# Kernel tuning notes

Measured on AMD Instinct MI355X. Metric: run time of the kernel, lower is better.

## Reference

```python
"""Bidirectional hybrid encoder trunk: DEPTH post-norm (DeepNorm) layers.

Each layer:
  z = x @ w_in  (single combined input projection, columns partitioned into
      [attention q | k | v | RG-LRU input | RG-LRU gelu gate | merge gate attn | merge gate rnn])
  branch A: banded-block sliding-window GQA (|i-j| <= 128) with partial rotary
            (first quarter of head dims, theta 5e5) and a learned per-head sink logit
  branch B: bidirectional RG-LRU (Griffin recurrent block): per-direction short
            width-4 depthwise conv (causal forward / anti-causal backward) and
            per-direction RG-LRU, directions summed, times gelu gate branch
  merge   : m = sigmoid(g_a) * (A @ w_proj_attn) + sigmoid(g_r) * (B @ w_proj_rnn)
  x <- LN(alpha * x + m @ w_out)
  channel mixer: GeGLU MLP with centred width-3 depthwise conv on the gate branch
  per-layer embedding: sigmoid(x @ w_ple_gate) * (p[i] @ w_ple)
  x <- LN(alpha * x + ffn(x) + ple)

Inputs: x (BATCH, SEQ, D_MODEL), p (DEPTH, BATCH, SEQ, 256), weights stacked over DEPTH.
Output: (BATCH, SEQ, D_MODEL).
"""
import jax, jax.numpy as jnp
from jax import lax
import numpy as np

D_MODEL = 1024
BATCH = 8
SEQ = 2048
DEPTH = 4

N_HEADS = 8
N_KV_HEADS = 2
HEAD_DIM = 128
Q_GROUP = N_HEADS // N_KV_HEADS
WINDOW = 128
BLOCK = 128
ROPE_THETA = 500000.0
ROPE_DIM = HEAD_DIM // 4
D_RNN = D_MODEL
N_RNN_BLOCKS = 4
RNN_BLOCK_W = D_RNN // N_RNN_BLOCKS
RNN_CONV_W = 4
RG_C = 8.0
D_FF = 3 * D_MODEL
FFN_CONV_W = 3
D_PLE = 256
LN_EPS = 1e-5
DN_ALPHA = (2 * DEPTH) ** 0.25
DN_BETA = (8 * DEPTH) ** -0.25

Q_WIDTH = N_HEADS * HEAD_DIM
KV_WIDTH = N_KV_HEADS * HEAD_DIM
IN_SIZES = (Q_WIDTH, KV_WIDTH, KV_WIDTH, D_RNN, D_RNN, D_MODEL, D_MODEL)
D_IN = sum(IN_SIZES)


def layer_norm(x, g, b):
    xf = x.astype(jnp.float32)
    mu = jnp.mean(xf, axis=-1, keepdims=True)
    var = jnp.mean(jnp.square(xf - mu), axis=-1, keepdims=True)
    y = (xf - mu) * lax.rsqrt(var + LN_EPS) * g.astype(jnp.float32) + b.astype(jnp.float32)
    return y.astype(x.dtype)


def rope_tables(seq_len, dtype):
    pos = jnp.arange(seq_len, dtype=jnp.float32)
    inv = ROPE_THETA ** (-jnp.arange(0, ROPE_DIM, 2, dtype=jnp.float32) / ROPE_DIM)
    ang = pos[:, None] * inv[None, :]
    return jnp.cos(ang).astype(dtype), jnp.sin(ang).astype(dtype)


def partial_rope(x, cos, sin):
    half = ROPE_DIM // 2
    x1, x2, rest = x[..., :half], x[..., half:ROPE_DIM], x[..., ROPE_DIM:]
    c = cos[None, :, None, :]
    s = sin[None, :, None, :]
    return jnp.concatenate([x1 * c - x2 * s, x2 * c + x1 * s, rest], axis=-1)


def band_blocks(t):
    bsz, s = t.shape[:2]
    nb = s // BLOCK
    tp = jnp.pad(t, ((0, 0), (BLOCK, BLOCK), (0, 0), (0, 0)))
    tb = tp.reshape(bsz, nb + 2, BLOCK, *t.shape[2:])
    return jnp.concatenate([tb[:, :-2], tb[:, 1:-1], tb[:, 2:]], axis=2)


def local_attention(q, k, v, sink):
    bsz, s = q.shape[:2]
    nb = s // BLOCK
    qb = q.reshape(bsz, nb, BLOCK, N_KV_HEADS, Q_GROUP, HEAD_DIM)
    kb = band_blocks(k)
    vb = band_blocks(v)
    logits = jnp.einsum('bnqhgd,bnkhd->bnhgqk', qb, kb,
                        preferred_element_type=jnp.float32) * (HEAD_DIM ** -0.5)
    qi = jnp.arange(BLOCK)[:, None]
    kj = jnp.arange(3 * BLOCK)[None, :]
    band = jnp.abs(kj - BLOCK - qi) <= WINDOW
    kpos = jnp.arange(nb)[:, None] * BLOCK - BLOCK + jnp.arange(3 * BLOCK)[None, :]
    in_range = (kpos >= 0) & (kpos < s)
    valid = band[None] & in_range[:, None, :]
    logits = jnp.where(valid[None, :, None, None], logits, -1e30)
    sink_col = jnp.broadcast_to(
        sink.astype(jnp.float32).reshape(1, 1, N_KV_HEADS, Q_GROUP, 1, 1),
        logits.shape[:-1] + (1,))
    probs = jax.nn.softmax(jnp.concatenate([logits, sink_col], axis=-1), axis=-1)[..., :-1]
    out = jnp.einsum('bnhgqk,bnkhd->bnqhgd', probs.astype(v.dtype), vb)
    return out.reshape(bsz, s, Q_WIDTH)


def directional_conv(x, w, b, reverse):
    kw = w.shape[0]
    s = x.shape[1]
    if reverse:
        xp = jnp.pad(x, ((0, 0), (0, kw - 1), (0, 0)))
        y = sum(w[k] * xp[:, k:k + s] for k in range(kw))
    else:
        xp = jnp.pad(x, ((0, 0), (kw - 1, 0), (0, 0)))
        y = sum(w[k] * xp[:, kw - 1 - k:kw - 1 - k + s] for k in range(kw))
    return y + b


def centred_conv(x, w, b):
    kw = w.shape[0]
    s = x.shape[1]
    pad = (kw - 1) // 2
    xp = jnp.pad(x, ((0, 0), (pad, pad), (0, 0)))
    return sum(w[k] * xp[:, k:k + s] for k in range(kw)) + b


def rg_lru(x, w_a, b_a, w_x, b_x, lam, reverse):
    bsz, s, c = x.shape
    xb = x.reshape(bsz, s, N_RNN_BLOCKS, RNN_BLOCK_W)
    gate_a = jax.nn.sigmoid(jnp.einsum('bsnc,ncd->bsnd', xb, w_a).reshape(bsz, s, c) + b_a)
    gate_x = jax.nn.sigmoid(jnp.einsum('bsnc,ncd->bsnd', xb, w_x).reshape(bsz, s, c) + b_x)
    log_a = -RG_C * gate_a.astype(jnp.float32) * jax.nn.softplus(-lam.astype(jnp.float32))
    a = jnp.exp(log_a)
    mult = jnp.sqrt(-jnp.expm1(2.0 * log_a))
    start = jnp.arange(s) == (s - 1 if reverse else 0)
    mult = jnp.where(start[None, :, None], 1.0, mult)
    u = x.astype(jnp.float32) * gate_x.astype(jnp.float32) * mult

    def combine(left, right):
        a_l, b_l = left
        a_r, b_r = right
        return a_l * a_r, a_r * b_l + b_r

    _, h = lax.associative_scan(combine, (a, u), reverse=reverse, axis=1)
    return h.astype(x.dtype)


def setup_inputs(seed: int = 0) -> dict:
    key = jax.random.key(seed)
    ks = jax.random.split(key, 32)
    f32 = jnp.float32
    L = DEPTH

    def nrm(k, shape, scale):
        return jax.random.normal(k, shape, f32) * scale

    rad = jax.random.uniform(ks[10], (L, 2, D_RNN), f32, 0.9, 0.999)
    return {
        "x": jax.random.normal(ks[0], (BATCH, SEQ, D_MODEL), f32),
        "p": jax.random.normal(ks[1], (DEPTH, BATCH, SEQ, D_PLE), f32),
        "ln_in_g": 1.0 + nrm(ks[2], (D_MODEL,), 0.02),
        "ln_in_b": nrm(ks[3], (D_MODEL,), 0.02),
        "w_in": nrm(ks[4], (L, D_MODEL, D_IN), D_MODEL ** -0.5),
        "attn_sink": nrm(ks[5], (L, N_HEADS), 0.5),
        "rnn_conv_w": nrm(ks[6], (L, 2, RNN_CONV_W, D_RNN), RNN_CONV_W ** -0.5),
        "rnn_conv_b": nrm(ks[7], (L, 2, D_RNN), 0.02),
        "rg_w_a": nrm(ks[8], (L, 2, N_RNN_BLOCKS, RNN_BLOCK_W, RNN_BLOCK_W), RNN_BLOCK_W ** -0.5),
        "rg_b_a": nrm(ks[9], (L, 2, D_RNN), 0.02),
        "rg_w_x": nrm(ks[11], (L, 2, N_RNN_BLOCKS, RNN_BLOCK_W, RNN_BLOCK_W), RNN_BLOCK_W ** -0.5),
        "rg_b_x": nrm(ks[12], (L, 2, D_RNN), 0.02),
        "rg_lambda": jnp.log(rad) - jnp.log1p(-rad),
        "w_proj_attn": nrm(ks[13], (L, Q_WIDTH, D_MODEL), Q_WIDTH ** -0.5),
        "w_proj_rnn": nrm(ks[14], (L, D_RNN, D_MODEL), D_RNN ** -0.5),
        "w_out": nrm(ks[15], (L, D_MODEL, D_MODEL), DN_BETA * D_MODEL ** -0.5),
        "ln1_g": 1.0 + nrm(ks[16], (L, D_MODEL), 0.02),
        "ln1_b": nrm(ks[17], (L, D_MODEL), 0.02),
        "w_up": nrm(ks[18], (L, D_MODEL, 2 * D_FF), D_MODEL ** -0.5),
        "ffn_conv_w": nrm(ks[19], (L, FFN_CONV_W, D_FF), FFN_CONV_W ** -0.5),
        "ffn_conv_b": nrm(ks[20], (L, D_FF), 0.02),
        "w_down": nrm(ks[21], (L, D_FF, D_MODEL), DN_BETA * D_FF ** -0.5),
        "w_ple": nrm(ks[22], (L, D_PLE, D_MODEL), DN_BETA * D_PLE ** -0.5),
        "w_ple_gate": nrm(ks[23], (L, D_MODEL, D_MODEL), D_MODEL ** -0.5),
        "ln2_g": 1.0 + nrm(ks[24], (L, D_MODEL), 0.02),
        "ln2_b": nrm(ks[25], (L, D_MODEL), 0.02),
    }


def reference(x, p, ln_in_g, ln_in_b, w_in, attn_sink, rnn_conv_w, rnn_conv_b,
              rg_w_a, rg_b_a, rg_w_x, rg_b_x, rg_lambda, w_proj_attn, w_proj_rnn,
              w_out, ln1_g, ln1_b, w_up, ffn_conv_w, ffn_conv_b, w_down,
              w_ple, w_ple_gate, ln2_g, ln2_b):
    bsz, s, _ = x.shape
    cos, sin = rope_tables(s, x.dtype)
    split_points = np.cumsum(IN_SIZES)[:-1].tolist()
    h = layer_norm(x, ln_in_g, ln_in_b)
    for i in range(DEPTH):
        z = h @ w_in[i]
        q, k, v, xr, yr, ga, gr = jnp.split(z, split_points, axis=-1)
        q = partial_rope(q.reshape(bsz, s, N_HEADS, HEAD_DIM), cos, sin)
        k = partial_rope(k.reshape(bsz, s, N_KV_HEADS, HEAD_DIM), cos, sin)
        v = v.reshape(bsz, s, N_KV_HEADS, HEAD_DIM)
        attn = local_attention(q, k, v, attn_sink[i])

        xf = directional_conv(xr, rnn_conv_w[i, 0], rnn_conv_b[i, 0], False)
        xb = directional_conv(xr, rnn_conv_w[i, 1], rnn_conv_b[i, 1], True)
        hr = (rg_lru(xf, rg_w_a[i, 0], rg_b_a[i, 0], rg_w_x[i, 0], rg_b_x[i, 0], rg_lambda[i, 0], False)
              + rg_lru(xb, rg_w_a[i, 1], rg_b_a[i, 1], rg_w_x[i, 1], rg_b_x[i, 1], rg_lambda[i, 1], True))
        rnn = hr * jax.nn.gelu(yr)

        merged = (jax.nn.sigmoid(ga) * (attn @ w_proj_attn[i])
                  + jax.nn.sigmoid(gr) * (rnn @ w_proj_rnn[i]))
        h = layer_norm(DN_ALPHA * h + merged @ w_out[i], ln1_g[i], ln1_b[i])

        gate, val = jnp.split(h @ w_up[i], 2, axis=-1)
        gate = centred_conv(gate, ffn_conv_w[i], ffn_conv_b[i])
        ffn = (jax.nn.gelu(gate) * val) @ w_down[i]
        ple = jax.nn.sigmoid(h @ w_ple_gate[i]) * (p[i] @ w_ple[i])
        h = layer_norm(DN_ALPHA * h + ffn + ple, ln2_g[i], ln2_b[i])
    return h
```

## Files before the change

### kernel.hip

```cpp
#include <hip/hip_runtime.h>
#include <hip/hip_cooperative_groups.h>
#include <cstdio>
#include <cstdint>
namespace cg = cooperative_groups;

#define LAS __attribute__((address_space(3)))
#define DI __device__ __forceinline__
typedef unsigned short bf16;
typedef short bf16x8 __attribute__((ext_vector_type(8)));
typedef float f32x4 __attribute__((ext_vector_type(4)));
typedef float f32x16 __attribute__((ext_vector_type(16)));
typedef unsigned u32x4 __attribute__((ext_vector_type(4)));
typedef unsigned u32x2 __attribute__((ext_vector_type(2)));
typedef __bf16 bf16x2_t __attribute__((ext_vector_type(2)));
typedef float f32x2_t __attribute__((ext_vector_type(2)));

constexpr int BATCH = 8, SEQ = 2048, D = 1024, DEPTH = 4, M = BATCH * SEQ;
constexpr int NH = 8, NKV = 2, HD = 128, DIN = 5632, DFF = 3072, DPLE = 256;
constexpr float LN_EPS = 1e-5f;
constexpr float DN_ALPHA = 1.6817928305074290f;
constexpr float LOG2E = 1.4426950408889634f;
constexpr float QSCALE = 0.08838834764831845f * LOG2E;

constexpr size_t MiB = 1u << 20;
// ... 84 lines not shown
#define PG8_MMA(ai, bj, At, Bt) do { __builtin_amdgcn_s_setprio(1); _Pragma("unroll") for (int m = 0; m < 4; ++m) _Pragma("unroll") for (int n = 0; n < 2; ++n) _Pragma("unroll") for (int k = 0; k < 2; ++k) \
        acc[ai][bj][m][n] = __builtin_amdgcn_mfma_f32_16x16x32_bf16(Bt[n][k], At[m][k], acc[ai][bj][m][n], 0, 0, 0); __builtin_amdgcn_s_setprio(0); } while (0)
#define PG8_WAIT_V(n) asm volatile("s_waitcnt vmcnt(" #n ")" ::: "memory")
#define PG8_WAIT_L(n) asm volatile("s_waitcnt lgkmcnt(" #n ")" ::: "memory")
#define PG8_BAR __builtin_amdgcn_s_barrier()
#define PG8_SCHED __builtin_amdgcn_sched_barrier(0)
    PG8_SCHED;
    Unit cur, nxt; int ui = 0;
    if (!S.next(0, cur)) return;
    f32x4 acc[2][2][4][2];
#pragma unroll
    for (int a = 0; a < 2; ++a)
#pragma unroll
        for (int b = 0; b < 2; ++b)
#pragma unroll
            for (int m = 0; m < 4; ++m)
#pragma unroll
                for (int n = 0; n < 2; ++n) acc[a][b][m][n] = (f32x4){0.f, 0.f, 0.f, 0.f};
    bf16x8 At[4][2], B0[2][2], B1[2][2];
    const char* cA = S.A(cur); const char* cB = S.B(cur);
    PG8_STAGE(PG8_SB(0, 0), cB, voffB); PG8_STAGE(PG8_SB(0, 1), cB + hstepB, voffB); PG8_STAGE(PG8_SA(0, 0), cA, voffA); PG8_STAGE(PG8_SA(0, 1), cA + hstepA, voffA);
    if (wr == 1) PG8_BAR;
    PG8_WAIT_V(2); PG8_BAR;
    PG8_STAGE(PG8_SB(1, 0), cB + kstep, voffB); PG8_STAGE(PG8_SA(1, 0), cA + kstep, voffA); PG8_STAGE(PG8_SB(1, 1), cB + hstepB + kstep, voffB);
    PG8_WAIT_V(6); PG8_BAR;
    for (;;) {
        const bool has_next = S.next(ui + 1, nxt);
        const char* nA = has_next ? S.A(nxt) : cA; const char* nB = has_next ? S.B(nxt) : cB;
#pragma unroll 1
        for (int t = 0; t < nt; t += 2) {
            const bool last = (t == nt - 2);
            const char* a1 = cA + (size_t)(t + 1) * kstep;
            const char* a2 = last ? nA : cA + (size_t)(t + 2) * kstep; const char* b2 = last ? nB : cB + (size_t)(t + 2) * kstep;
            const char* a3 = a2 + kstep; const char* b3 = b2 + kstep;
            PG8_LDB(B0, 0, 0); PG8_LDB(B1, 0, 1); PG8_SCHED; PG8_LDA(At, 0, 0); PG8_STAGE(PG8_SA(1, 1), a1 + hstepA, voffA);
            PG8_WAIT_V(8); PG8_WAIT_L(0); PG8_BAR; PG8_MMA(0, 0, At, B0); PG8_MMA(0, 1, At, B1); PG8_BAR; PG8_SCHED;
            PG8_LDA(At, 0, 1); PG8_STAGE(PG8_SB(0, 0), b2, voffB); PG8_STAGE(PG8_SB(0, 1), b2 + hstepB, voffB); PG8_STAGE(PG8_SA(0, 0), a2, voffA);
            PG8_WAIT_V(8); PG8_WAIT_L(0); PG8_BAR; PG8_MMA(1, 0, At, B0); PG8_MMA(1, 1, At, B1); PG8_BAR; PG8_SCHED;
            PG8_LDB(B0, 1, 0); PG8_LDB(B1, 1, 1); PG8_SCHED; PG8_LDA(At, 1, 0); PG8_STAGE(PG8_SA(0, 1), a2 + hstepA, voffA);
            PG8_WAIT_V(8); PG8_WAIT_L(0); PG8_BAR; PG8_MMA(0, 0, At, B0); PG8_MMA(0, 1, At, B1); PG8_BAR; PG8_SCHED;
            PG8_LDA(At, 1, 1); PG8_STAGE(PG8_SB(1, 0), b3, voffB); PG8_STAGE(PG8_SB(1, 1), b3 + hstepB, voffB); PG8_STAGE(PG8_SA(1, 0), a3, voffA);
            PG8_WAIT_V(8); PG8_WAIT_L(0); PG8_BAR; PG8_MMA(1, 0, At, B0); PG8_MMA(1, 1, At, B1); PG8_BAR; PG8_SCHED;
        }
        if (wr == 0) PG8_BAR;
        if constexpr (!Epi::AFTER_DRAIN) E(acc, cur, wr, wc, fr, fq);
        if (!has_next) break;
#pragma unroll
        for (int a = 0; a < 2; ++a)
#pragma unroll
            for (int b = 0; b < 2; ++b)
#pragma unroll
                for (int m = 0; m < 4; ++m)
#pragma unroll
                    for (int n = 0; n < 2; ++n) acc[a][b][m][n] = (f32x4){0.f, 0.f, 0.f, 0.f};
        cur = nxt; cA = nA; cB = nB; ++ui;
        if (wr == 1) PG8_BAR;
    }
    PG8_WAIT_V(0);
    PG8_BAR;
    PG8_SCHED;
    if constexpr (Epi::AFTER_DRAIN) E.fused(acc, cur, wr, wc, fr, fq, lds, tid);
#undef PG8_SA
#undef PG8_SB
#undef PG8_STAGE
#undef PG8_LDA
#undef PG8_LDB
#undef PG8_MMA
#undef PG8_WAIT_V
#undef PG8_WAIT_L
#undef PG8_BAR
#undef PG8_SCHED
}
}
using pg8::Unit;
typedef f32x4 AccT[2][2][4][2];
#define EPI_ARGS const f32x4 (&acc)[2][2][4][2], const Unit& u, int wr, int wc, int fr, int fq
#define EPI_FOR_ROWS _Pragma("unroll") for (int ai = 0; ai < 2; ++ai) _Pragma("unroll") for (int m = 0; m < 4; ++m)
#define EPI_ROW (u.pm * 256 + ai * 128 + wr * 64 + m * 16 + fr)
#define EPI_V8(bj) { acc[ai][bj][m][0][0], acc[ai][bj][m][0][1], acc[ai][bj][m][0][2], acc[ai][bj][m][0][3], acc[ai][bj][m][1][0], acc[ai][bj][m][1][1], acc[ai][bj][m][1][2], acc[ai][bj][m][1][3] }

struct EpiIn {
    static constexpr bool AFTER_DRAIN = false;
    bf16* Z; const float* rope; int lite;
    DI void operator()(EPI_ARGS) const {
        if (lite == 2) return;
        const int pn = u.pn; size_t base; int ldc, colt, mode;
        if (pn < 4) { base = Z_Q; ldc = 1024; colt = pn * 256; mode = 0; }
        else if (pn == 4) { base = Z_K; ldc = 256; colt = 0; mode = 0; }
        else if (pn == 5) { base = Z_V; ldc = 256; colt = 0; mode = 1; }
        else { const int arr = (pn - 6) >> 2; base = (size_t)M * (1536 + 1024 * arr); ldc = 1024; colt = ((pn - 6) & 3) * 256; mode = arr <= 1 ? 1 : 3; }
        if (lite == 1) mode = 1;
        const float qs = pn < 4 ? QSCALE : 1.f;
        const bool rope_w = (mode == 0) && (wc == 0);
        EPI_FOR_ROWS {
            const int row = EPI_ROW;
            bf16* rowp = Z + base + (size_t)row * ldc + colt + wc * 32 + 8 * fq;
            f32x4 cs[4];
            if (rope_w) { const f32x4* rp = (const f32x4*)(rope + ((row & (SEQ - 1)) * 16 + 8 * (fq & 1)) * 2);
#pragma unroll
                for (int i = 0; i < 4; ++i) cs[i] = rp[i]; }
#pragma unroll
            for (int bj = 0; bj < 2; ++bj) {
                float v[8] = EPI_V8(bj);
                if (mode == 0) {
                    if (rope_w) {
#pragma unroll
                        for (int e = 0; e < 8; ++e) { const float pr = shx(v[e], 32, fq * 16 + fr); const float cc = cs[e >> 1][(e & 1) * 2], ss = cs[e >> 1][(e & 1) * 2 + 1];
                            v[e] = v[e] * cc + (fq < 2 ? -pr * ss : pr * ss); }
                    }
#pragma unroll
                    for (int e = 0; e < 8; ++e) v[e] *= qs;
                } else if (mode == 2) {
#pragma unroll
                    for (int e = 0; e < 8; ++e) v[e] = gelu_t(v[e]);
                } else if (mode == 3) {
#pragma unroll
                    for (int e = 0; e < 8; ++e) v[e] = sigm(v[e]);
                }
                *(u32x4*)(rowp + bj * 128) = pack8(v);
            }
        }
    }
};
struct EpiGate {
    static constexpr bool AFTER_DRAIN = false;
    const bf16* XFB; bf16* LA; bf16* U; const float* b_a; const float* b_x; const float* lam;
    DI void operator()(EPI_ARGS) const {
        const int dir = u.g >> 2, blk = u.g & 3;
        const int ch0 = blk * 256 + u.pn * 128 + wc * 32 + 8 * fq;
        float ba[8], bx[8], cl[8];
#pragma unroll
        for (int e = 0; e < 8; ++e) { ba[e] = -LOG2E * b_a[dir * 1024 + ch0 + e]; bx[e] = -LOG2E * b_x[dir * 1024 + ch0 + e];
            const float l = lam[dir * 1024 + ch0 + e]; cl[e] = -8.f * __builtin_amdgcn_logf(1.f + __builtin_amdgcn_exp2f(-LOG2E * l)); }
        u32x4 xw[2][4];
        EPI_FOR_ROWS xw[ai][m] = *(const u32x4*)(XFB + ((size_t)dir * M + EPI_ROW) * 1024 + ch0);
        EPI_FOR_ROWS {
            const int row = EPI_ROW;
            const size_t off = ((size_t)dir * M + row) * 1024 + ch0;
            float x[8]; unpack8(xw[ai][m], x);
            const float va[8] = EPI_V8(0); const float vx[8] = EPI_V8(1);
            float la[8], uu[8];
#pragma unroll
            for (int e = 0; e < 8; ++e) {
                const float ea = 1.f + __builtin_amdgcn_exp2f(fminf(-LOG2E * va[e] + ba[e], 60.f)), ex = 1.f + __builtin_amdgcn_exp2f(fminf(-LOG2E * vx[e] + bx[e], 60.f));
                const float r = __builtin_amdgcn_rcpf(ea * ex);
                la[e] = (r * ex) * cl[e]; uu[e] = x[e] * (r * ea); }
            *(u32x4*)(LA + off) = pack8(la); *(u32x4*)(U + off) = pack8(uu);
            __builtin_amdgcn_sched_barrier(0);
        }
    }
};
enum { EP_PA = 0, EP_PR, EP_PLE1, EP_PLE2 };
template <int MODE> struct EpiX {
    static constexpr bool AFTER_DRAIN = false;
    bf16* Tb;
    float* TR;
    const bf16* S;
    bf16* O;
    struct RowIn { u32x4 t[2]; f32x4 r[2][2]; u32x4 s[2]; };
    DI void load(RowIn& in, size_t off0) const {
#pragma unroll
        for (int bj = 0; bj < 2; ++bj) { const size_t off = off0 + bj * 128;
            if constexpr (MODE == EP_PA || MODE == EP_PR) in.s[bj] = *(const u32x4*)(S + off);
            if constexpr (MODE == EP_PR || MODE == EP_PLE2) in.t[bj] = *(const u32x4*)(Tb + off);
            if constexpr (MODE == EP_PLE2) { in.r[bj][0] = *(const f32x4*)(TR + off); in.r[bj][1] = *(const f32x4*)(TR + off + 4); } }
    }
    DI void operator()(EPI_ARGS) const {
        const size_t base = (size_t)(u.pm * 256 + wr * 64 + fr) * 1024 + u.pn * 256 + wc * 32 + 8 * fq;
        RowIn buf[2];
        if constexpr (MODE == EP_PR || MODE == EP_PLE2 || MODE == EP_PA) load(buf[0], base);
#pragma unroll
        for (int it = 0; it < 8; ++it) {
            const int ai = it >> 2, m = it & 3;
            const size_t off0 = base + (size_t)(ai * 128 + m * 16) * 1024;
            if constexpr (MODE != EP_PLE1) { if (it + 1 < 8) load(buf[(it + 1) & 1], base + (size_t)(((it + 1) >> 2) * 128 + ((it + 1) & 3) * 16) * 1024); }
            const RowIn& in = buf[it & 1];
#pragma unroll
            for (int bj = 0; bj < 2; ++bj) {
                const size_t off = off0 + bj * 128;
                float v[8] = EPI_V8(bj);
                if constexpr (MODE == EP_PA) { float sg[8]; unpack8(in.s[bj], sg);
#pragma unroll
                    for (int e = 0; e < 8; ++e) v[e] *= sg[e];
                    *(u32x4*)(Tb + off) = pack8(v); }
                if constexpr (MODE == EP_PR) { float sg[8], t[8]; unpack8(in.s[bj], sg); unpack8(in.t[bj], t);
#pragma unroll
                    for (int e = 0; e < 8; ++e) v[e] = t[e] + v[e] * sg[e];
                    *(u32x4*)(O + off) = pack8(v); }
                if constexpr (MODE == EP_PLE1) { *(u32x4*)(Tb + off) = pack8(v); }
                if constexpr (MODE == EP_PLE2) { float p[8]; unpack8(in.t[bj], p); const f32x4 t0 = in.r[bj][0], t1 = in.r[bj][1];
                    *(f32x4*)(TR + off) = (f32x4){DN_ALPHA * t0[0] + sigm(v[0]) * p[0], DN_ALPHA * t0[1] + sigm(v[1]) * p[1], DN_ALPHA * t0[2] + sigm(v[2]) * p[2], DN_ALPHA * t0[3] + sigm(v[3]) * p[3]};
                    *(f32x4*)(TR + off + 4) = (f32x4){DN_ALPHA * t1[0] + sigm(v[4]) * p[4], DN_ALPHA * t1[1] + sigm(v[5]) * p[5], DN_ALPHA * t1[2] + sigm(v[6]) * p[6], DN_ALPHA * t1[3] + sigm(v[7]) * p[7]}; }
            }
            if constexpr (MODE != EP_PLE1) __builtin_amdgcn_sched_barrier(0);
        }
    }
};
struct EpiLn {
    static constexpr bool AFTER_DRAIN = true;
    float* trunk; bf16* HB; const float* g; const float* bt; unsigned long long* X; unsigned* cnt; float scale;
    DI void operator()(EPI_ARGS) const {}
    DI void fused(f32x4 (&acc)[2][2][4][2], const Unit& u, int wr, int wc, int fr, int fq, LAS unsigned char* lds, int tid) const {
        LAS f32x2_t* P = (LAS f32x2_t*)lds;
        LAS f32x2_t* Sst = (LAS f32x2_t*)(lds + 8192);
// ... 74 lines not shown
            if (fr == 0) { LAS float* p = xch + ((gi * 4 + wc) * 2 + 0) * 32 + 8 * fq; *(LAS f32x4*)p = acc[ai][0][0][0]; *(LAS f32x4*)(p + 4) = acc[ai][0][0][1]; }
            if (fr == 15) { LAS float* p = xch + ((gi * 4 + wc) * 2 + 1) * 32 + 8 * fq; *(LAS f32x4*)p = acc[ai][0][3][0]; *(LAS f32x4*)(p + 4) = acc[ai][0][3][1]; } }
        LDS_WAIT(); __builtin_amdgcn_s_barrier(); asm volatile("" ::: "memory");
        const bool seq_first = (u.pm & 7) == 0, seq_last = (u.pm & 7) == 7;
#pragma unroll
        for (int ai = 0; ai < 2; ++ai) { const int gi = 2 * ai + wr;
            float pf[8], nf[8];
#pragma unroll
            for (int e = 0; e < 8; ++e) { pf[e] = 0.f; nf[e] = 0.f; }
            if (gi > 0) { const LAS float* p = xch + (((gi - 1) * 4 + wc) * 2 + 1) * 32 + 8 * fq; const f32x4 a = *(const LAS f32x4*)p, b = *(const LAS f32x4*)(p + 4);
#pragma unroll
                for (int e = 0; e < 4; ++e) { pf[e] = a[e]; pf[e + 4] = b[e]; } }
            if (gi < 3) { const LAS float* p = xch + (((gi + 1) * 4 + wc) * 2 + 0) * 32 + 8 * fq; const f32x4 a = *(const LAS f32x4*)p, b = *(const LAS f32x4*)(p + 4);
#pragma unroll
                for (int e = 0; e < 4; ++e) { nf[e] = a[e]; nf[e + 4] = b[e]; } }
#pragma unroll
            for (int m = 0; m < 4; ++m) {
                const int row = EPI_ROW;
                float cv[8], o[8];
#pragma unroll
                for (int e = 0; e < 8; ++e) {
                    const float g = acc[ai][0][m][e >> 2][e & 3];
                    const float upn = dpp_ror1(g), dnn = dpp_ror15(g);
                    const float upe = (m > 0) ? dpp_ror1(acc[ai][0][m > 0 ? m - 1 : 0][e >> 2][e & 3]) : pf[e];
                    const float dne = (m < 3) ? dpp_ror15(acc[ai][0][m < 3 ? m + 1 : 3][e >> 2][e & 3]) : nf[e];
                    const float up = (fr == 0) ? upe : upn, dn = (fr == 15) ? dne : dnn;
                    cv[e] = bb[e] + w0[e] * up + w1[e] * g + w2[e] * dn;
                    o[e] = gelu_t(cv[e]) * acc[ai][1][m][e >> 2][e & 3];
                }
                *(u32x4*)(ACT + (size_t)row * DFF + ch0) = pack8(o);
                if (gi == 0 && m == 0 && fr == 0 && !seq_first) { float* sp = SIDE + ((size_t)u.pm * 2 + 0) * SIDE_STRIDE + ch0;
                    *(f32x4*)sp = (f32x4){cv[0], cv[1], cv[2], cv[3]}; *(f32x4*)(sp + 4) = (f32x4){cv[4], cv[5], cv[6], cv[7]};
                    *(f32x4*)(sp + DFF) = acc[ai][1][m][0]; *(f32x4*)(sp + DFF + 4) = acc[ai][1][m][1]; *(f32x4*)(sp + 2 * DFF) = acc[ai][0][m][0]; *(f32x4*)(sp + 2 * DFF + 4) = acc[ai][0][m][1]; }
                if (gi == 3 && m == 3 && fr == 15 && !seq_last) { float* sp = SIDE + ((size_t)u.pm * 2 + 1) * SIDE_STRIDE + ch0;
                    *(f32x4*)sp = (f32x4){cv[0], cv[1], cv[2], cv[3]}; *(f32x4*)(sp + 4) = (f32x4){cv[4], cv[5], cv[6], cv[7]};
                    *(f32x4*)(sp + DFF) = acc[ai][1][m][0]; *(f32x4*)(sp + DFF + 4) = acc[ai][1][m][1]; *(f32x4*)(sp + 2 * DFF) = acc[ai][0][m][0]; *(f32x4*)(sp + 2 * DFF + 4) = acc[ai][0][m][1]; }
                __builtin_amdgcn_sched_barrier(0);
            }
        }
    }
};
DI void geglu_fix(const int wid_s, bf16* ACT, const float* SIDE, const float* fw, const float* fb, int c, int G) {
    const int tid = get_tid(wid_s);
    for (int i = c * 512 + tid; i < 63 * (DFF / 4); i += G * 512) {
        const int pm = i / (DFF / 4), ch = (i % (DFF / 4)) * 4;
        if ((pm & 7) == 7) continue;
        const float* sl = SIDE + ((size_t)pm * 2 + 1) * SIDE_STRIDE + ch;
        const float* sf = SIDE + ((size_t)(pm + 1) * 2 + 0) * SIDE_STRIDE + ch;
        const f32x4 pl = *(const f32x4*)sl, vl = *(const f32x4*)(sl + DFF), gl = *(const f32x4*)(sl + 2 * DFF);
        const f32x4 pf = *(const f32x4*)sf, vf = *(const f32x4*)(sf + DFF), gf = *(const f32x4*)(sf + 2 * DFF);
        const f32x4 w0 = *(const f32x4*)(fw + ch), w2 = *(const f32x4*)(fw + 2 * DFF + ch);
        float ol[4], of[4];
#pragma unroll
        for (int e = 0; e < 4; ++e) { ol[e] = gelu_t(pl[e] + w2[e] * gf[e]) * vl[e]; of[e] = gelu_t(pf[e] + w0[e] * gl[e]) * vf[e]; }
        *(u32x2*)(ACT + (size_t)(pm * 256 + 255) * DFF + ch) = (u32x2){pk2(ol[0], ol[1]), pk2(ol[2], ol[3])};
        *(u32x2*)(ACT + (size_t)(pm * 256 + 256) * DFF + ch) = (u32x2){pk2(of[0], of[1]), pk2(of[2], of[3])};
    }
}
DI void ln_rows(const float* src, float* dstf, bf16* dstb, const float* g, const float* bt, int gw, int NGW, int lane) {
    for (int mrow = gw; mrow < M; mrow += NGW) {
        const f32x4* xr = (const f32x4*)(src + (size_t)mrow * D) + lane;
        f32x4 v[4]; float s = 0.f;
#pragma unroll
        for (int j = 0; j < 4; ++j) { v[j] = xr[64 * j]; s += (v[j].x + v[j].y) + (v[j].z + v[j].w); }
        const float mean = wave_sum(s, lane) * (1.f / D); float s2 = 0.f;
#pragma unroll
        for (int j = 0; j < 4; ++j) { v[j] = v[j] - mean; s2 += (v[j].x * v[j].x + v[j].y * v[j].y) + (v[j].z * v[j].z + v[j].w * v[j].w); }
        const float rstd = __builtin_amdgcn_rsqf(wave_sum(s2, lane) * (1.f / D) + LN_EPS);
        f32x4* of = (f32x4*)(dstf + (size_t)mrow * D) + lane; u32x2* ob = (u32x2*)(dstb + (size_t)mrow * D) + lane;
#pragma unroll
        for (int j = 0; j < 4; ++j) { const f32x4 gg = ((const f32x4*)g)[lane + 64 * j], bb = ((const f32x4*)bt)[lane + 64 * j];
            const f32x4 y = v[j] * rstd * gg + bb; of[64 * j] = y; ob[64 * j] = (u32x2){pk2(y.x, y.y), pk2(y.z, y.w)}; }
    }
}
DI void tr_item(const float* W, int N, bf16* WT, int ldt, int rowmode, int dup, LAS float* scr, int kb, int nb, int lane) {
    const int k0 = 64 * kb, n0 = 32 * nb;
#pragma unroll 8
    for (int i = 0; i < 32; ++i) { const int kk = 2 * i + (lane >> 5); scr[kk * 33 + (lane & 31)] = W[(size_t)(k0 + kk) * N + n0 + (lane & 31)]; }
    LDS_WAIT(); asm volatile("" ::: "memory");
    const int c = lane & 7;
#pragma unroll
    for (int j = 0; j < 4; ++j) { const int n = (lane >> 3) + 8 * j; const LAS float* s = scr + (8 * c) * 33 + n;
        u32x4 o; o.x = pk2(s[0 * 33], s[1 * 33]); o.y = pk2(s[2 * 33], s[3 * 33]); o.z = pk2(s[4 * 33], s[5 * 33]); o.w = pk2(s[6 * 33], s[7 * 33]);
        const int nn = n0 + n; const int row = rowmode == 0 ? nn : ((nn >> 7) * 256 + (rowmode - 1) * 128 + (nn & 127));
        *(u32x4*)(WT + (size_t)row * ldt + k0 + 8 * c) = o; if (dup) *(u32x4*)(WT + (size_t)row * ldt + 1024 + k0 + 8 * c) = o; }
    LDS_WAIT(); asm volatile("" ::: "memory");
}
struct InPtrs { const float* in[26]; };
typedef const __attribute__((address_space(4))) unsigned char* kptr_t;
#define INP(i) (*(const float* const __attribute__((address_space(4)))*)(kp + 8 * (i)))
enum { CJ_IN = 1, CJ_G = 2, CJ_PA = 4, CJ_PR = 8, CJ_O = 16, CJ_UP = 32, CJ_DN = 64, CJ_PLE = 128, CJ_PG = 256, CJ_P = 512, CJ_ALL = 1023 };
DI void convert_layer(kptr_t kp, unsigned char* ws, int l, int mask, LAS unsigned char* lds, int gw, int NGW, int wave, int lane) {
    LAS float* scr = (LAS float*)(lds + wave * 8448);
    bf16* Wb = (bf16*)(ws + WS_W);
    if (mask & CJ_IN) for (int r = gw; r < 16 * 176; r += NGW) tr_item(INP(4) + (size_t)l * D * DIN, DIN, Wb + W_IN, D, 0, 0, scr, r / 176, r % 176, lane);
    if (mask & CJ_G) for (int r = gw; r < 512; r += NGW) { const int x = r >> 8, rr = r & 255, g = rr >> 5, q = rr & 31;
        tr_item(INP(x ? 10 : 8) + ((size_t)l * 8 + g) * 65536, 256, Wb + W_G + (size_t)g * 512 * 256, 256, 1 + x, 0, scr, q / 8, q % 8, lane); }
    if (mask & CJ_PA) for (int r = gw; r < 512; r += NGW) tr_item(INP(13) + (size_t)l * D * D, D, Wb + W_PA, D, 0, 0, scr, r / 32, r % 32, lane);
    if (mask & CJ_PR) for (int r = gw; r < 512; r += NGW) tr_item(INP(14) + (size_t)l * D * D, D, Wb + W_PR, D, 0, 0, scr, r / 32, r % 32, lane);
    if (mask & CJ_O) for (int r = gw; r < 512; r += NGW) tr_item(INP(15) + (size_t)l * D * D, D, Wb + W_O, D, 0, 0, scr, r / 32, r % 32, lane);
    if (mask & CJ_UP) for (int r = gw; r < 16 * 192; r += NGW) { const int kb = r / 192, nb = r % 192, hf = nb >= 96;
        tr_item(INP(18) + (size_t)l * D * 2 * DFF + hf * DFF, 2 * DFF, Wb + W_UP, D, 1 + hf, 0, scr, kb, nb - hf * 96, lane); }
    if (mask & CJ_DN) for (int r = gw; r < 48 * 32; r += NGW) tr_item(INP(21) + (size_t)l * DFF * D, D, Wb + W_DN, DFF, 0, 0, scr, r / 32, r % 32, lane);
    if (mask & CJ_PLE) for (int r = gw; r < 4 * 32; r += NGW) tr_item(INP(22) + (size_t)l * DPLE * D, D, Wb + W_PLE, DPLE, 0, 0, scr, r / 32, r % 32, lane);
    if (mask & CJ_PG) for (int r = gw; r < 512; r += NGW) tr_item(INP(23) + (size_t)l * D * D, D, Wb + W_PG, D, 0, 0, scr, r / 32, r % 32, lane);
    if (mask & CJ_P) {
        const float* P = INP(1) + (size_t)l * M * DPLE; bf16* PB = (bf16*)(ws + WS_PB);
        for (size_t i = (size_t)gw * 64 + lane; i < (size_t)M * DPLE / 8; i += (size_t)NGW * 64) {
            const f32x4 a = ((const f32x4*)P)[2 * i], b = ((const f32x4*)P)[2 * i + 1];
            ((u32x4*)PB)[i] = (u32x4){pk2(a.x, a.y), pk2(a.z, a.w), pk2(b.x, b.y), pk2(b.z, b.w)};
        }
    }
}
DI void rope_table(float* rope, int gtid, int nthr) {
    for (int i = gtid; i < SEQ * 16; i += nthr) {
        const int pos = i >> 4, j = i & 15;
        const float inv = exp2f(-(float)j * (18.931568569324174f / 16.0f));
        const float ang = (float)pos * inv;
        const double rev = (double)ang * 0.15915494309189535; const float fr = (float)(rev - floor(rev));
        rope[2 * i] = __builtin_amdgcn_cosf(fr); rope[2 * i + 1] = __builtin_amdgcn_sinf(fr);
    }
}
DI void conv_phase(const int wid_s, const bf16* xr, bf16* XFB, const float* cw, const float* cb, int c, int G) {
    const int tid = get_tid(wid_s); const int cg8 = (tid & 127) * 8, sub = tid >> 7;
    for (int it = c; it < M / 32; it += G) {
        const int r0 = it * 32 + sub * 8; const int t0 = r0 & (SEQ - 1);
        u32x4 xin[14];
#pragma unroll
        for (int i = 0; i < 14; ++i) { const int t = t0 - 3 + i; xin[i] = (t >= 0 && t < SEQ) ? *(const u32x4*)(xr + (size_t)(r0 - 3 + i) * 1024 + cg8) : (u32x4){0u, 0u, 0u, 0u}; }
#pragma unroll
        for (int dir = 0; dir < 2; ++dir) {
            float w[4][8], b8[8];
#pragma unroll
            for (int k = 0; k < 4; ++k) { const f32x4 w0 = *(const f32x4*)(cw + (dir * 4 + k) * 1024 + cg8), w1 = *(const f32x4*)(cw + (dir * 4 + k) * 1024 + cg8 + 4);
                w[k][0] = w0.x; w[k][1] = w0.y; w[k][2] = w0.z; w[k][3] = w0.w; w[k][4] = w1.x; w[k][5] = w1.y; w[k][6] = w1.z; w[k][7] = w1.w; }
            { const f32x4 w0 = *(const f32x4*)(cb + dir * 1024 + cg8), w1 = *(const f32x4*)(cb + dir * 1024 + cg8 + 4);
                b8[0] = w0.x; b8[1] = w0.y; b8[2] = w0.z; b8[3] = w0.w; b8[4] = w1.x; b8[5] = w1.y; b8[6] = w1.z; b8[7] = w1.w; }
#pragma unroll
            for (int j = 0; j < 8; ++j) {
                float o[8];
#pragma unroll
                for (int e = 0; e < 8; ++e) o[e] = b8[e];
#pragma unroll
                for (int k = 0; k < 4; ++k) { float xv[8]; unpack8(xin[dir ? (j + 3 + k) : (j + 3 - k)], xv);
#pragma unroll
                    for (int e = 0; e < 8; ++e) o[e] += w[k][e] * xv[e]; }
                *(u32x4*)(XFB + ((size_t)dir * M + r0 + j) * 1024 + cg8) = pack8(o);
            }
        }
    }
}
DI void attn_phase(const int wid_s, LAS unsigned char* lds, const bf16* zq, const bf16* zk, const bf16* zv, bf16* att, const float* sink, int c, int G) {
    const int tid = get_tid(wid_s); const int w = wid_s, lane = tid & 63, l32 = lane & 31, h = lane >> 5;
    LAS unsigned char* Ks = lds;
    LAS unsigned char* Vt = lds + 34816;
    for (int L = c; L < 512; L += G) {
        const int it = (L & 7) * 64 + (L >> 3);
        const int pair = it & 1, kvh = (it >> 1) & 1, n = (it >> 2) & 15, b = it >> 6;
        const int hq = kvh * 4 + pair * 2 + (w >> 2);
        const int qrl = (w & 3) * 32 + l32;
        const size_t qrow = (size_t)b * SEQ + n * 128 + qrl;
        bf16x8 qf[8];
#pragma unroll
        for (int c8 = 0; c8 < 8; ++c8) qf[c8] = *(const bf16x8*)(zq + qrow * 1024 + hq * 128 + c8 * 16 + h * 8);
        float mrun = sink[hq] * LOG2E, lrun = 1.f;
        f32x16 o[4];
#pragma unroll
        for (int dd = 0; dd < 4; ++dd)
#pragma unroll
            for (int i = 0; i < 16; ++i) o[dd][i] = 0.f;
        for (int kc = 0; kc < 3; ++kc) {
            const int kb = n - 1 + kc; if (kb < 0 || kb > 15) continue;
            __syncthreads();
            const size_t krow0 = (size_t)b * SEQ + kb * 128;
#pragma unroll
            for (int i = 0; i < 4; ++i) { const int piece = tid + i * 512; const int r = piece >> 4, cc = piece & 15;
                const u32x4 kv = *(const u32x4*)(zk + (krow0 + r) * 256 + kvh * 128 + cc * 8);
                *(LAS u32x4*)(Ks + r * 272 + cc * 16) = kv; }
// ... 170 lines not shown
    if (tid == 0) {
        unsigned* bar = b.bar;
        __builtin_amdgcn_s_waitcnt(0);
        unsigned nloc = b.st[0], nx = b.st[1];
        if (nloc == 0u) { xcd_barrier_complete(bar, b.x, nloc, nx); b.st[0] = nloc; b.st[1] = nx; }
        const unsigned old = xb_add(&bar[XB_XSUB(b.x)], 1u);
        const unsigned gen = old / nloc;
        if (old + 1u == (gen + 1u) * nloc) {
            __builtin_amdgcn_fence(__ATOMIC_RELEASE, "agent");
            asm volatile("s_waitcnt vmcnt(0)" ::: "memory");
            const unsigned og = xb_add(&bar[XB_TOP], 1u);
            const unsigned tg = og / nx;
            if (og + 1u == (tg + 1u) * nx) xb_add(&bar[XB_TOPGEN], 1u);
            else XB_SPIN(xb_ld(&bar[XB_TOPGEN]) == tg, bar);
            __builtin_amdgcn_fence(__ATOMIC_ACQUIRE, "agent");
            xb_add(&bar[XB_XGEN(b.x)], 1u);
            asm volatile("s_waitcnt vmcnt(0)" ::: "memory");
        } else {
            XB_SPIN(xb_ld(&bar[XB_XGEN(b.x)]) == gen, bar);
            __builtin_amdgcn_fence(__ATOMIC_ACQUIRE, "agent");
            asm volatile("s_waitcnt vmcnt(0)" ::: "memory");
        }
    }
    __syncthreads();
}

struct Args { InPtrs I; float* out; unsigned char* ws; int ph_lo, ph_hi; };
#ifndef ONLY
#define ONLY -1
#endif
#define CASE_ON(n) if constexpr (ONLY < 0 || ONLY == (n))
#ifndef PROBE_K
#define PROBE_K -1
#endif
constexpr int PH_PER_LAYER = 9 + (PROBE_K >= 0 ? 1 : 0), N_PHASES = 1 + DEPTH * PH_PER_LAYER;

__global__ void __launch_bounds__(512, 2) fwd_kernel(Args args) {
    extern __shared__ __attribute__((aligned(16))) unsigned char lds_raw[];
    LAS unsigned char* lds = (LAS unsigned char*)lds_raw;
    cg::grid_group grid = cg::this_grid();
    const int wid_s = __builtin_amdgcn_readfirstlane((int)threadIdx.x >> 6);
    XcdBarrier bar;
    {
        const int tid0 = get_tid(wid_s);
        unsigned* barw = (unsigned*)(args.ws + WS_BAR);
        volatile LAS unsigned* st = (volatile LAS unsigned*)(lds + 131072 + 64);
        if (blockIdx.x == 0) { for (int i = tid0; i < XCD_BAR_WORDS; i += 512) __hip_atomic_store(barw + i, 0u, __ATOMIC_RELAXED, __HIP_MEMORY_SCOPE_AGENT);
            unsigned* cw = (unsigned*)(args.ws + WS_CNT); for (int i = tid0; i < CNT_WORDS; i += 512) __hip_atomic_store(cw + i, 0u, __ATOMIC_RELAXED, __HIP_MEMORY_SCOPE_AGENT); }
        if (tid0 < 2) st[tid0] = 0u;
        __syncthreads();
        grid.sync();
        bar = xcd_barrier_post(barw, st, tid0);
    }
    for (int ph = args.ph_lo; ph < args.ph_hi; ++ph) {
        kptr_t kp = (kptr_t)__builtin_amdgcn_kernarg_segment_ptr(); asm volatile("" : "+s"(kp));
        float* trunk = *(float* const __attribute__((address_space(4)))*)(kp + 208);
        unsigned char* ws = *(unsigned char* const __attribute__((address_space(4)))*)(kp + 216);
        const int wave = wid_s;
        int G = gridDim.x, c = blockIdx.x; asm volatile("" : "+s"(G), "+s"(c));
        const int gw = c * 8 + wave, NGW = G * 8;
        float* rope = (float*)(ws + WS_ROPE);
        bf16* Wb = (bf16*)(ws + WS_W); bf16* PB = (bf16*)(ws + WS_PB); bf16* HB = (bf16*)(ws + WS_HB); bf16* Z = (bf16*)(ws + WS_Z);
        bf16* ATT = (bf16*)(ws + WS_ATT); bf16* XFB = (bf16*)(ws + WS_XFB); bf16* UB = (bf16*)(ws + WS_EXTRA); bf16* T = (bf16*)(ws + WS_EXTRA);
        bf16* LAb = Z; bf16* HG = XFB; bf16* ACT = Z; float* SIDE = (float*)(ws + WS_ATT);
        if (ph > args.ph_lo) { xcd_barrier(bar, get_tid(wid_s));
#ifdef PROBE_SYNC2
            xcd_barrier(bar, get_tid(wid_s));
#endif
        }
        if (ph == 0) { CASE_ON(100) {
            const int tid = get_tid(wid_s), lane = tid & 63;
            convert_layer(kp, ws, 0, CJ_ALL, lds, gw, NGW, wave, lane);
            ln_rows(INP(0), trunk, HB, INP(2), INP(3), gw, NGW, lane);
            rope_table(rope, c * 512 + tid, G * 512); }
            continue;
        }
        const int l = (ph - 1) / PH_PER_LAYER; int k = (ph - 1) % PH_PER_LAYER; if (PROBE_K >= 0 && k == 9) k = PROBE_K;
        switch (k) {
        case 0: CASE_ON(0) {
#ifndef PROBE_LITE
#define PROBE_LITE 0
#endif
            const bool rerun = (ph - 1) % PH_PER_LAYER == 9;
            pg8::TileOrder S; S.init(M, DIN, G, c, HB, D, Wb + W_IN, D);
            EpiIn E{Z, rope, rerun ? PROBE_LITE : 0};
            pg8::gemm_phase(lds, wid_s, D, D, S, E);
            {
                kptr_t kp2 = (kptr_t)__builtin_amdgcn_kernarg_segment_ptr(); int c2 = blockIdx.x, ph2 = ph; asm volatile("" : "+s"(kp2), "+s"(c2), "+s"(ph2));
                const int l2 = (ph2 - 1) / PH_PER_LAYER, k2 = (ph2 - 1) % PH_PER_LAYER;
                unsigned char* ws2 = *(unsigned char* const __attribute__((address_space(4)))*)(kp2 + 216);
                if (l2 > 0 && c2 >= 128 && k2 == 0) { kptr_t kp = kp2; convert_layer(kp, ws2, l2, CJ_ALL & ~CJ_IN, lds, (c2 - 128) * 8 + wid_s, 128 * 8, wid_s, get_tid(wid_s) & 63); }
            }
        } break;
        case 1: CASE_ON(1) {
            attn_phase(wid_s, lds, Z + Z_Q, Z + Z_K, Z + Z_V, ATT, INP(5) + l * NH, c, G);
            conv_phase(wid_s, Z + Z_XR, XFB, INP(6) + (size_t)l * 2 * 4 * D, INP(7) + (size_t)l * 2 * D, c, G);
            __syncthreads();
            if (l + 1 < DEPTH) convert_layer(kp, ws, l + 1, CJ_IN, lds, gw, NGW, wave, get_tid(wid_s) & 63);
        } break;
        case 2: CASE_ON(2) {
            pg8::GateOrder S{G, c, (const char*)XFB, (const char*)(Wb + W_G)};
            EpiGate E{XFB, LAb, UB, INP(9) + (size_t)l * 2 * D, INP(11) + (size_t)l * 2 * D, INP(12) + (size_t)l * 2 * D};
            pg8::gemm_phase(lds, wid_s, 256, 1024, S, E);
        } break;
        case 3: CASE_ON(3) {
            scan_phase(wid_s, lds, LAb, UB, Z + Z_GY, HG, c, G);
        } break;
        case 4: CASE_ON(4) {
            { pg8::TileOrder S; S.init(M, D, G, c, ATT, D, Wb + W_PA, D); EpiX<EP_PA> E{T, nullptr, Z + Z_SA, nullptr}; pg8::gemm_phase(lds, wid_s, D, D, S, E); }
            { pg8::TileOrder S; S.init(M, D, G, c, HG, D, Wb + W_PR, D); EpiX<EP_PR> E{T, nullptr, Z + Z_SR, HB}; pg8::gemm_phase(lds, wid_s, D, D, S, E); }
        } break;
        case 5: CASE_ON(5) {
            pg8::TileOrder S; S.init(M, D, G, c, HB, D, Wb + W_O, D);
            EpiLn E{trunk, HB, INP(16) + (size_t)l * D, INP(17) + (size_t)l * D, (unsigned long long*)(ws + WS_ATT + 16 * MiB), (unsigned*)(ws + WS_CNT) + (2 * l) * 1024, DN_ALPHA};
            pg8::gemm_phase(lds, wid_s, D, D, S, E);
        } break;
        case 6: CASE_ON(6) {
            pg8::TileOrder S; S.init(M, 2 * DFF, G, c, HB, D, Wb + W_UP, D);
            EpiUpG E{ACT, SIDE, INP(19) + (size_t)l * 3 * DFF, INP(20) + (size_t)l * DFF, (LAS float*)(lds + 131072 + 1024)};
            pg8::gemm_phase(lds, wid_s, D, D, S, E);
        } break;
        case 7: CASE_ON(7) {
            geglu_fix(wid_s, ACT, SIDE, INP(19) + (size_t)l * 3 * DFF, INP(20) + (size_t)l * DFF, c, G);
            { pg8::TileOrder S; S.init(M, D, G, c, PB, DPLE, Wb + W_PLE, DPLE); EpiX<EP_PLE1> E{T, nullptr, nullptr, nullptr}; pg8::gemm_phase(lds, wid_s, DPLE, DPLE, S, E); }
            { pg8::TileOrder S; S.init(M, D, G, c, HB, D, Wb + W_PG, D); EpiX<EP_PLE2> E{T, trunk, nullptr, nullptr}; pg8::gemm_phase(lds, wid_s, D, D, S, E); }
        } break;
        case 8: CASE_ON(8) {
            pg8::TileOrder S; S.init(M, D, G, c, ACT, DFF, Wb + W_DN, DFF);
            EpiLn E{trunk, HB, INP(24) + (size_t)l * D, INP(25) + (size_t)l * D, (unsigned long long*)(ws + WS_ATT + 16 * MiB), (unsigned*)(ws + WS_CNT) + (2 * l + 1) * 1024, 1.f};
            pg8::gemm_phase(lds, wid_s, DFF, DFF, S, E);
        } break;
        }
    }
}

extern "C" void kernel_launch(void* const* d_in, const int* in_sizes, int n_in, void* d_out, int out_size, void* d_ws, size_t ws_size, hipStream_t stream) {
    static int grid = 0;
    if (grid == 0) {
        if (n_in != 26 || out_size != M * D || ws_size < WS_END) { fprintf(stderr, "kernel_launch: unexpected sizes n_in %d out %d ws %zu\n", n_in, out_size, ws_size); grid = -1; return; }
        int dev = 0, cus = 0, per_cu = 0;
        hipGetDevice(&dev); hipDeviceGetAttribute(&cus, hipDeviceAttributeMultiprocessorCount, dev);
        if (hipFuncSetAttribute((const void*)fwd_kernel, hipFuncAttributeMaxDynamicSharedMemorySize, LDS_BYTES) != hipSuccess) { fprintf(stderr, "kernel_launch: hipFuncSetAttribute failed\n"); grid = -1; return; }
        hipOccupancyMaxActiveBlocksPerMultiprocessor(&per_cu, (const void*)fwd_kernel, 512, LDS_BYTES);
        (void)hipGetLastError();
        if (per_cu < 1) per_cu = 1;
        grid = cus * 1;
        if (grid > 256) grid = 256;
        if (grid != 256) { fprintf(stderr, "kernel_launch: needs a 256-CU device (one 256x256 unit per workgroup in the fused-LayerNorm phases)\n"); grid = -1; return; }
        fprintf(stderr, "kernel_launch: cus %d per_cu %d grid %d ws %zu\n", cus, per_cu, grid, ws_size);
    }
    if (grid < 0) return;
    Args a{};
    for (int i = 0; i < 26; ++i) a.I.in[i] = (const float*)d_in[i];
    a.out = (float*)d_out; a.ws = (unsigned char*)d_ws; a.ph_lo = 0; a.ph_hi = N_PHASES;
    void* kargs[] = {&a};
    hipError_t e = hipLaunchCooperativeKernel((const void*)fwd_kernel, dim3(grid), dim3(512), kargs, LDS_BYTES, stream);
    if (e != hipSuccess) fprintf(stderr, "kernel_launch: cooperative launch failed: %s\n", hipGetErrorString(e));
}
```

Baseline: 4.210 ms.

## Permute rope columns in input weight to drop lane shuffles in epilogue

The input-projection weight transpose now permutes the first 32 columns of each q/k head so that rotary pairs land in the same lane, four apart. The rope epilogue then rotates pairs in registers instead of using cross-lane shuffles. The epilogue is also split into per-mode template instantiations to remove runtime branches. Separately, the next layer's weight conversion on workgroups 128 and above now runs before the input GEMM instead of after it, with an added block barrier. This could change how that work overlaps with the GEMM.

```diff
diff --git a/kernel.hip b/kernel.hip
--- a/kernel.hip
+++ b/kernel.hip
@@ -190,6 +190,30 @@
 struct EpiIn {
     static constexpr bool AFTER_DRAIN = false;
     bf16* Z; const float* rope; int lite;
+    template <int MODE> DI void rows(EPI_ARGS, size_t base, int ldc, int colt, float qs) const {
+        EPI_FOR_ROWS {
+            const int row = EPI_ROW;
+            bf16* rowp = Z + base + (size_t)row * ldc + colt + wc * 32 + 8 * fq;
+            f32x4 c0, c1;
+            if constexpr (MODE == 4) { const f32x4* rp = (const f32x4*)(rope + ((row & (SEQ - 1)) * 16 + 4 * fq) * 2); c0 = rp[0]; c1 = rp[1]; }
+#pragma unroll
+            for (int bj = 0; bj < 2; ++bj) {
+                float v[8] = EPI_V8(bj);
+                if constexpr (MODE == 4) {
+                    const float cc[4] = {c0[0], c0[2], c1[0], c1[2]}, ss[4] = {c0[1], c0[3], c1[1], c1[3]};
+#pragma unroll
+                    for (int e = 0; e < 4; ++e) { const float x1 = v[e], x2 = v[e + 4]; v[e] = (x1 * cc[e] - x2 * ss[e]) * qs; v[e + 4] = (x2 * cc[e] + x1 * ss[e]) * qs; }
+                } else if constexpr (MODE == 0) {
+#pragma unroll
+                    for (int e = 0; e < 8; ++e) v[e] *= qs;
+                } else if constexpr (MODE == 3) {
+#pragma unroll
+                    for (int e = 0; e < 8; ++e) v[e] = sigm(v[e]);
+                }
+                *(u32x4*)(rowp + bj * 128) = pack8(v);
+            }
+        }
+    }
     DI void operator()(EPI_ARGS) const {
         if (lite == 2) return;
         const int pn = u.pn; size_t base; int ldc, colt, mode;
@@ -199,35 +223,10 @@
         else { const int arr = (pn - 6) >> 2; base = (size_t)M * (1536 + 1024 * arr); ldc = 1024; colt = ((pn - 6) & 3) * 256; mode = arr <= 1 ? 1 : 3; }
         if (lite == 1) mode = 1;
         const float qs = pn < 4 ? QSCALE : 1.f;
-        const bool rope_w = (mode == 0) && (wc == 0);
-        EPI_FOR_ROWS {
-            const int row = EPI_ROW;
-            bf16* rowp = Z + base + (size_t)row * ldc + colt + wc * 32 + 8 * fq;
-            f32x4 cs[4];
-            if (rope_w) { const f32x4* rp = (const f32x4*)(rope + ((row & (SEQ - 1)) * 16 + 8 * (fq & 1)) * 2);
-#pragma unroll
-                for (int i = 0; i < 4; ++i) cs[i] = rp[i]; }
-#pragma unroll
-            for (int bj = 0; bj < 2; ++bj) {
-                float v[8] = EPI_V8(bj);
-                if (mode == 0) {
-                    if (rope_w) {
-#pragma unroll
-                        for (int e = 0; e < 8; ++e) { const float pr = shx(v[e], 32, fq * 16 + fr); const float cc = cs[e >> 1][(e & 1) * 2], ss = cs[e >> 1][(e & 1) * 2 + 1];
-                            v[e] = v[e] * cc + (fq < 2 ? -pr * ss : pr * ss); }
-                    }
-#pragma unroll
-                    for (int e = 0; e < 8; ++e) v[e] *= qs;
-                } else if (mode == 2) {
-#pragma unroll
-                    for (int e = 0; e < 8; ++e) v[e] = gelu_t(v[e]);
-                } else if (mode == 3) {
-#pragma unroll
-                    for (int e = 0; e < 8; ++e) v[e] = sigm(v[e]);
-                }
-                *(u32x4*)(rowp + bj * 128) = pack8(v);
-            }
-        }
+        if (mode == 0 && wc == 0) rows<4>(acc, u, wr, wc, fr, fq, base, ldc, colt, qs);
+        else if (mode == 0) { if (pn < 4) rows<0>(acc, u, wr, wc, fr, fq, base, ldc, colt, qs); else rows<1>(acc, u, wr, wc, fr, fq, base, ldc, colt, qs); }
+        else if (mode == 3) rows<3>(acc, u, wr, wc, fr, fq, base, ldc, colt, qs);
+        else rows<1>(acc, u, wr, wc, fr, fq, base, ldc, colt, qs);
     }
 };
 struct EpiGate {
@@ -468,7 +467,10 @@
 #pragma unroll
     for (int j = 0; j < 4; ++j) { const int n = (lane >> 3) + 8 * j; const LAS float* s = scr + (8 * c) * 33 + n;
         u32x4 o; o.x = pk2(s[0 * 33], s[1 * 33]); o.y = pk2(s[2 * 33], s[3 * 33]); o.z = pk2(s[4 * 33], s[5 * 33]); o.w = pk2(s[6 * 33], s[7 * 33]);
-        const int nn = n0 + n; const int row = rowmode == 0 ? nn : ((nn >> 7) * 256 + (rowmode - 1) * 128 + (nn & 127));
+        const int nn = n0 + n; int row;
+        if (rowmode == 0) row = nn;
+        else if (rowmode == 3) { const int d = nn & 127; row = (nn < 1280 && d < 32) ? (nn & ~31) + 8 * ((d & 15) >> 2) + 4 * (d >> 4) + (d & 3) : nn; }
+        else row = (nn >> 7) * 256 + (rowmode - 1) * 128 + (nn & 127);
         *(u32x4*)(WT + (size_t)row * ldt + k0 + 8 * c) = o; if (dup) *(u32x4*)(WT + (size_t)row * ldt + 1024 + k0 + 8 * c) = o; }
     LDS_WAIT(); asm volatile("" ::: "memory");
 }
@@ -479,7 +481,7 @@
 DI void convert_layer(kptr_t kp, unsigned char* ws, int l, int mask, LAS unsigned char* lds, int gw, int NGW, int wave, int lane) {
     LAS float* scr = (LAS float*)(lds + wave * 8448);
     bf16* Wb = (bf16*)(ws + WS_W);
-    if (mask & CJ_IN) for (int r = gw; r < 16 * 176; r += NGW) tr_item(INP(4) + (size_t)l * D * DIN, DIN, Wb + W_IN, D, 0, 0, scr, r / 176, r % 176, lane);
+    if (mask & CJ_IN) for (int r = gw; r < 16 * 176; r += NGW) tr_item(INP(4) + (size_t)l * D * DIN, DIN, Wb + W_IN, D, 3, 0, scr, r / 176, r % 176, lane);
     if (mask & CJ_G) for (int r = gw; r < 512; r += NGW) { const int x = r >> 8, rr = r & 255, g = rr >> 5, q = rr & 31;
         tr_item(INP(x ? 10 : 8) + ((size_t)l * 8 + g) * 65536, 256, Wb + W_G + (size_t)g * 512 * 256, 256, 1 + x, 0, scr, q / 8, q % 8, lane); }
     if (mask & CJ_PA) for (int r = gw; r < 512; r += NGW) tr_item(INP(13) + (size_t)l * D * D, D, Wb + W_PA, D, 0, 0, scr, r / 32, r % 32, lane);
@@ -816,15 +818,11 @@
 #define PROBE_LITE 0
 #endif
             const bool rerun = (ph - 1) % PH_PER_LAYER == 9;
+            if (l > 0 && c >= 128 && !rerun) convert_layer(kp, ws, l, CJ_ALL & ~CJ_IN, lds, (c - 128) * 8 + wave, 128 * 8, wave, get_tid(wid_s) & 63);
+            __syncthreads();
             pg8::TileOrder S; S.init(M, DIN, G, c, HB, D, Wb + W_IN, D);
             EpiIn E{Z, rope, rerun ? PROBE_LITE : 0};
             pg8::gemm_phase(lds, wid_s, D, D, S, E);
-            {
-                kptr_t kp2 = (kptr_t)__builtin_amdgcn_kernarg_segment_ptr(); int c2 = blockIdx.x, ph2 = ph; asm volatile("" : "+s"(kp2), "+s"(c2), "+s"(ph2));
-                const int l2 = (ph2 - 1) / PH_PER_LAYER, k2 = (ph2 - 1) % PH_PER_LAYER;
-                unsigned char* ws2 = *(unsigned char* const __attribute__((address_space(4)))*)(kp2 + 216);
-                if (l2 > 0 && c2 >= 128 && k2 == 0) { kptr_t kp = kp2; convert_layer(kp, ws2, l2, CJ_ALL & ~CJ_IN, lds, (c2 - 128) * 8 + wid_s, 128 * 8, wid_s, get_tid(wid_s) & 63); }
-            }
         } break;
         case 1: CASE_ON(1) {
             attn_phase(wid_s, lds, Z + Z_Q, Z + Z_K, Z + Z_V, ATT, INP(5) + l * NH, c, G);
```

Result: faster. 3.942 ms (-6.4%).
